# Performance work log

Hardware: AMD Instinct MI355X
Metric: run time of the kernel (lower is better)

The kernel has to match this reference:

```python
import jax, jax.numpy as jnp
from jax import lax
import numpy as np

D_MODEL = 1024
BATCH = 8
SEQ = 2048
DEPTH = 2
DEC_BATCH = 128
DEC_SEQ = 1

CHUNK = 128
D_CM = D_MODEL
CM_GROUPS = 8
CM_GROUP_DIM = D_CM // CM_GROUPS
EXPAND = 2
D_INNER = EXPAND * D_MODEL
SSD_HEAD_DIM = 64
SSD_HEADS = D_INNER // SSD_HEAD_DIM
SSD_GROUPS = 4
SSD_STATE = 128
CONV_K = 4
CONV_DIM = D_INNER + 2 * SSD_GROUPS * SSD_STATE
D_FF = ((8 * D_MODEL + 3 * 256 - 1) // (3 * 256)) * 256
IN_COLS = 2 * D_CM + D_INNER + CONV_DIM + SSD_HEADS + 2 * D_MODEL
ALPHA = (2 * DEPTH) ** 0.25
BETA = (8 * DEPTH) ** -0.25
LN_EPS = 1e-5


def layer_norm(x, g, b):
    xf = x.astype(jnp.float32)
    mu = jnp.mean(xf, axis=-1, keepdims=True)
    var = jnp.mean(jnp.square(xf - mu), axis=-1, keepdims=True)
    y = (xf - mu) * lax.rsqrt(var + LN_EPS)
    return (y * g.astype(jnp.float32) + b.astype(jnp.float32)).astype(x.dtype)


def rms_norm(x, g):
    xf = x.astype(jnp.float32)
    y = xf * lax.rsqrt(jnp.mean(jnp.square(xf), axis=-1, keepdims=True) + LN_EPS)
    return (y * g.astype(jnp.float32)).astype(x.dtype)


def causal_dwconv(xp, w, b):
    L = xp.shape[1] - CONV_K + 1
    out = b
    for k in range(CONV_K):
        out = out + xp[:, k:k + L] * w[k]
    return out


def chunk_spatial_mix(v, w_s, b_s):
    Bsz, L, _ = v.shape
    ch = min(CHUNK, L)
    nc = L // ch
    mask = jnp.tril(jnp.ones((ch, ch), dtype=bool))
    w = jnp.where(mask[None], w_s[:, :ch, :ch], 0.0).astype(v.dtype)
    bias = b_s[:, :ch].astype(v.dtype)
    v4 = v.reshape(Bsz, nc, ch, CM_GROUPS, CM_GROUP_DIM)
    out = jnp.einsum('gij,bcjgd->bcigd', w, v4) + bias.T[None, None, :, :, None]
    return out.reshape(Bsz, L, D_CM)


def ssd_scan(x, dt, a, bm, cm, h0):
    Bsz, L, H, P = x.shape
    G, N = SSD_GROUPS, SSD_STATE
    E = H // G
    ch = min(CHUNK, L)
    nc = L // ch
    f32 = jnp.float32
    xdt = (x.astype(f32) * dt[..., None]).reshape(Bsz, nc, ch, G, E, P)
    bmf = bm.astype(f32).reshape(Bsz, nc, ch, G, N)
    cmf = cm.astype(f32).reshape(Bsz, nc, ch, G, N)
    acum = jnp.cumsum((dt * a).reshape(Bsz, nc, ch, G, E), axis=2)
    seg = acum[:, :, :, None] - acum[:, :, None, :]
    causal = jnp.tril(jnp.ones((ch, ch), dtype=bool))[None, None, :, :, None, None]
    lmat = jnp.exp(jnp.where(causal, seg, -jnp.inf))
    cb = jnp.einsum('bclgn,bcsgn->bclsg', cmf, bmf)
    y_diag = jnp.einsum('bclsg,bclsge,bcsgep->bclgep', cb, lmat, xdt)
    decay_to_end = jnp.exp(acum[:, :, -1:] - acum)
    chunk_states = jnp.einsum('bclgn,bclge,bclgep->bcgepn', bmf, decay_to_end, xdt)
    chunk_decay = jnp.exp(acum[:, :, -1])

    def step(h, inp):
        dec, st = inp
        return h * dec[..., None, None] + st, h

    h_init = h0.astype(f32).reshape(Bsz, G, E, P, N)
    h_last, h_prev = lax.scan(step, h_init,
                              (jnp.moveaxis(chunk_decay, 1, 0), jnp.moveaxis(chunk_states, 1, 0)))
    y_off = jnp.einsum('bclgn,bclge,cbgepn->bclgep', cmf, jnp.exp(acum), h_prev)
    y = (y_diag + y_off).reshape(Bsz, L, H, P).astype(x.dtype)
    return y, h_last.reshape(Bsz, H, P, N)


def block(x, c, conv_buf, h0, lp):
    Bsz, L, _ = x.shape
    mod = jax.nn.silu(c) @ lp['w_ada'] + lp['b_ada']
    sh1, sc1, g1, sh2, sc2, g2 = jnp.split(mod[:, None, :], 6, axis=-1)
    h = x * (1 + sc1) + sh1
    proj = h @ lp['w_in']
    cuts = np.cumsum([D_CM, D_CM, D_INNER, CONV_DIM, SSD_HEADS, D_MODEL]).tolist()
    u, v, z, xbc, dt_raw, gate_cm, gate_ssd = jnp.split(proj, cuts, axis=-1)

    u = jax.nn.gelu(u, approximate=False)
    v = layer_norm(jax.nn.gelu(v, approximate=False), lp['ln_v_g'], lp['ln_v_b'])
    out_cm = u * chunk_spatial_mix(v, lp['w_spatial'], lp['b_spatial'])

    xbc_full = jnp.concatenate([conv_buf.astype(xbc.dtype), xbc], axis=1)
    new_conv = xbc_full[:, xbc_full.shape[1] - (CONV_K - 1):]
    xbc_c = jax.nn.silu(causal_dwconv(xbc_full, lp['conv_w'], lp['conv_b']))
    xs, bm, cmat = jnp.split(xbc_c, [D_INNER, D_INNER + SSD_GROUPS * SSD_STATE], axis=-1)
    xs = xs.reshape(Bsz, L, SSD_HEADS, SSD_HEAD_DIM)
    bm = bm.reshape(Bsz, L, SSD_GROUPS, SSD_STATE)
    cmat = cmat.reshape(Bsz, L, SSD_GROUPS, SSD_STATE)
    dt = jax.nn.softplus((dt_raw + lp['dt_bias']).astype(jnp.float32))
    a = -jnp.exp(lp['a_log'].astype(jnp.float32))
    y, h_last = ssd_scan(xs, dt, a, bm, cmat, h0)
    y = y + lp['d_skip'][:, None] * xs
    y = rms_norm(y.reshape(Bsz, L, D_INNER) * jax.nn.silu(z), lp['ssd_norm_w'])

    merged = (jax.nn.sigmoid(gate_cm + lp['b_gate'][:D_MODEL]) * (out_cm @ lp['w_cm_br'])
              + jax.nn.sigmoid(gate_ssd + lp['b_gate'][D_MODEL:]) * (y @ lp['w_ssd_br']))
    x = layer_norm(ALPHA * x + g1 * (merged @ lp['w_o']), lp['ln1_g'], lp['ln1_b'])

    h2 = x * (1 + sc2) + sh2
    ffn = (jax.nn.silu(h2 @ lp['w_ffn_gate']) * (h2 @ lp['w_ffn_up'])) @ lp['w_ffn_down']
    x = layer_norm(ALPHA * x + g2 * ffn, lp['ln2_g'], lp['ln2_b'])
    return x, new_conv, h_last.astype(h0.dtype), v


def setup_inputs(seed: int = 0) -> dict:
    key = jax.random.key(seed)
    ks = iter(jax.random.split(key, 40))
    f32 = jnp.float32

    def nrm(shape, s):
        return jax.random.normal(next(ks), shape, f32) * s

    dt0 = jnp.exp(jax.random.uniform(next(ks), (DEPTH, SSD_HEADS), f32,
                                     np.log(1e-3).astype(np.float32), np.log(1e-1).astype(np.float32)))
    return {
        'x_prompt': nrm((BATCH, SEQ, D_MODEL), 1.0),
        'x_sample': nrm((DEC_BATCH, DEC_SEQ, D_MODEL), 1.0),
        'state_ssd': nrm((DEPTH, DEC_BATCH, SSD_HEADS, SSD_HEAD_DIM, SSD_STATE), 0.1),
        'state_conv': nrm((DEPTH, DEC_BATCH, CONV_K - 1, CONV_DIM), 1.0),
        'c_prompt': nrm((BATCH, D_MODEL), 1.0),
        'c_sample': nrm((DEC_BATCH, D_MODEL), 1.0),
        'w_ada': nrm((DEPTH, D_MODEL, 6 * D_MODEL), 0.5 * D_MODEL ** -0.5),
        'b_ada': nrm((DEPTH, 6 * D_MODEL), 0.02),
        'w_in': nrm((DEPTH, D_MODEL, IN_COLS), D_MODEL ** -0.5),
        'b_gate': nrm((DEPTH, 2 * D_MODEL), 0.02),
        'ln_v_g': 1.0 + nrm((DEPTH, D_CM), 0.02),
        'ln_v_b': nrm((DEPTH, D_CM), 0.02),
        'w_spatial': nrm((DEPTH, CM_GROUPS, CHUNK, CHUNK), 0.5 * CHUNK ** -0.5),
        'b_spatial': 1.0 + nrm((DEPTH, CM_GROUPS, CHUNK), 0.02),
        'conv_w': nrm((DEPTH, CONV_K, CONV_DIM), CONV_K ** -0.5),
        'conv_b': nrm((DEPTH, CONV_DIM), 0.02),
        'dt_bias': dt0 + jnp.log(-jnp.expm1(-dt0)),
        'a_log': jnp.log(jax.random.uniform(next(ks), (DEPTH, SSD_HEADS), f32, 1.0, 16.0)),
        'd_skip': 1.0 + nrm((DEPTH, SSD_HEADS), 0.02),
        'ssd_norm_w': 1.0 + nrm((DEPTH, D_INNER), 0.02),
        'w_cm_br': nrm((DEPTH, D_CM, D_MODEL), D_CM ** -0.5),
        'w_ssd_br': nrm((DEPTH, D_INNER, D_MODEL), D_INNER ** -0.5),
        'w_o': nrm((DEPTH, D_MODEL, D_MODEL), BETA * D_MODEL ** -0.5),
        'ln1_g': 1.0 + nrm((DEPTH, D_MODEL), 0.02),
        'ln1_b': nrm((DEPTH, D_MODEL), 0.02),
        'w_ffn_gate': nrm((DEPTH, D_MODEL, D_FF), D_MODEL ** -0.5),
        'w_ffn_up': nrm((DEPTH, D_MODEL, D_FF), D_MODEL ** -0.5),
        'w_ffn_down': nrm((DEPTH, D_FF, D_MODEL), BETA * D_FF ** -0.5),
        'ln2_g': 1.0 + nrm((DEPTH, D_MODEL), 0.02),
        'ln2_b': nrm((DEPTH, D_MODEL), 0.02),
    }


def reference(x_prompt, x_sample, state_ssd, state_conv, c_prompt, c_sample,
              w_ada, b_ada, w_in, b_gate, ln_v_g, ln_v_b, w_spatial, b_spatial,
              conv_w, conv_b, dt_bias, a_log, d_skip, ssd_norm_w, w_cm_br, w_ssd_br,
              w_o, ln1_g, ln1_b, w_ffn_gate, w_ffn_up, w_ffn_down, ln2_g, ln2_b):
    def layer_params(i):
        return {'w_ada': w_ada[i], 'b_ada': b_ada[i], 'w_in': w_in[i], 'b_gate': b_gate[i],
                'ln_v_g': ln_v_g[i], 'ln_v_b': ln_v_b[i], 'w_spatial': w_spatial[i],
                'b_spatial': b_spatial[i], 'conv_w': conv_w[i], 'conv_b': conv_b[i],
                'dt_bias': dt_bias[i], 'a_log': a_log[i], 'd_skip': d_skip[i],
                'ssd_norm_w': ssd_norm_w[i], 'w_cm_br': w_cm_br[i], 'w_ssd_br': w_ssd_br[i],
                'w_o': w_o[i], 'ln1_g': ln1_g[i], 'ln1_b': ln1_b[i], 'w_ffn_gate': w_ffn_gate[i],
                'w_ffn_up': w_ffn_up[i], 'w_ffn_down': w_ffn_down[i], 'ln2_g': ln2_g[i],
                'ln2_b': ln2_b[i]}

    xp = x_prompt
    conv0_p = jnp.zeros((BATCH, CONV_K - 1, CONV_DIM), x_prompt.dtype)
    h0_p = jnp.zeros((BATCH, SSD_HEADS, SSD_HEAD_DIM, SSD_STATE), state_ssd.dtype)
    conv_p, ssd_p = [], []
    xs = x_sample
    conv_s, ssd_s, v_s = [], [], []
    for i in range(DEPTH):
        lp = layer_params(i)
        xp, cp, hp, _ = block(xp, c_prompt, conv0_p, h0_p, lp)
        conv_p.append(cp)
        ssd_p.append(hp)
        xs, cs, hs, vs = block(xs, c_sample, state_conv[i], state_ssd[i], lp)
        conv_s.append(cs)
        ssd_s.append(hs)
        v_s.append(vs)
    return (xp, xs, jnp.stack(ssd_p), jnp.stack(conv_p), jnp.stack(ssd_s), jnp.stack(conv_s), jnp.stack(v_s))
```

## Files before the change

### kernel.hip

```cpp
#include <hip/hip_runtime.h>
#include <hip/hip_cooperative_groups.h>
#include <cstdio>
namespace cg = cooperative_groups;

#ifndef REP_W
#define REP_W 1
#define REP_G1 1
#define REP_C 1
#define REP_S1 1
#define REP_S3 1
#define REP_G2 1
#define REP_G4 1
#endif
#ifndef MK_ONE_LAUNCH
#define MK_ONE_LAUNCH 1
#endif

typedef unsigned short bf16_t;
typedef short bf16x8 __attribute__((ext_vector_type(8)));
typedef float f32x16 __attribute__((ext_vector_type(16)));
typedef float f32x4 __attribute__((ext_vector_type(4)));
typedef unsigned u32x4 __attribute__((ext_vector_type(4)));

constexpr int DM = 1024, NB = 8, SEQ = 2048, MPR = NB * SEQ, NS = 128, MT = MPR + NS;
// ... 28 lines not shown
__device__ __forceinline__ unsigned pk2(float lo, float hi) { unsigned r; asm("v_cvt_pk_bf16_f32 %0, %1, %2" : "=v"(r) : "v"(lo), "v"(hi)); return r; }
__device__ __forceinline__ bf16_t f2bf(float f) { return (bf16_t)(pk2(f, 0.f) & 0xffffu); }
__device__ __forceinline__ float lo16(unsigned u) { return __uint_as_float(u << 16); }
__device__ __forceinline__ float hi16(unsigned u) { return __uint_as_float(u & 0xffff0000u); }
__device__ __forceinline__ float sigmoid_f(float x) { return __builtin_amdgcn_rcpf(1.f + __builtin_amdgcn_exp2f(x * -1.44269504089f)); }
__device__ __forceinline__ float silu_f(float x) { return x * sigmoid_f(x); }
__device__ __forceinline__ float gelu_f(float v) {
    const float av = fabsf(v), t = __builtin_amdgcn_rcpf(av * 0.2316418882f + 1.0f);
    float q = t * 0.5307027145f + (-0.7265760135f); q = q * t + 0.7107068705f; q = q * t + (-0.142248368f); q = q * t + 0.127414796f; q = q * t;
    const float e = __builtin_amdgcn_exp2f((v * v) * (-0.72134752044f));
    const float m = v * (q * e);
    return v < 0.f ? m : v - m;
}
typedef float f32x2 __attribute__((ext_vector_type(2)));
__device__ __forceinline__ f32x2 gelu_pk2(float a, float b) { return (f32x2){gelu_f(a), gelu_f(b)}; }
__device__ __forceinline__ float softplus_f(float x) { return fmaxf(x, 0.f) + __logf(1.f + __expf(-fabsf(x))); }
__device__ __forceinline__ int modrow(int m) { return m < MPR ? (m >> 11) : (NB + m - MPR); }
__device__ __forceinline__ float wave_sum(float v) {
#pragma unroll
    for (int o = 32; o > 0; o >>= 1) v += __shfl_xor(v, o);
    return v;
}

__device__ __forceinline__ int tidx() { int t = threadIdx.x & 255; asm volatile("" : "+v"(t)); return t; }
__device__ __forceinline__ int vhalf() { return __builtin_amdgcn_readfirstlane((int)(threadIdx.x >> 8)); }
__device__ __forceinline__ int bidx() { int b = 2 * blockIdx.x + vhalf(); asm volatile("" : "+s"(b)); return b; }
__device__ __forceinline__ int vgrid() { return 2 * gridDim.x; }

__device__ __forceinline__ void gemm_mainloop(f32x16 (&acc)[2][2], const bf16_t* __restrict__ A, int lda, const bf16_t* __restrict__ Bt, int ldb,
                                              int K, int m0, int n0, bf16_t* smem) {
    const int tid = tidx(), lane = tid & 63, wave = tid >> 6, wm = wave >> 1, wn = wave & 1;
    const int lr = tid >> 3, lc = (tid & 7) * 8;
    const bf16_t* Ap = A + (size_t)(m0 + lr) * lda + lc;
    const bf16_t* Bp = Bt + (size_t)(n0 + lr) * ldb + lc;
    u32x4 ra0, ra1, ra2, ra3, rb0, rb1, rb2, rb3, sa0, sa1, sa2, sa3, sb0, sb1, sb2, sb3;
#define G_LOAD(A0, A1, A2, A3, B0, B1, B2, B3, koff)                                           \
    A0 = *(const u32x4*)(Ap + (koff)); A1 = *(const u32x4*)(Ap + (size_t)32 * lda + (koff));   \
    A2 = *(const u32x4*)(Ap + (size_t)64 * lda + (koff)); A3 = *(const u32x4*)(Ap + (size_t)96 * lda + (koff)); \
    B0 = *(const u32x4*)(Bp + (koff)); B1 = *(const u32x4*)(Bp + (size_t)32 * ldb + (koff));   \
    B2 = *(const u32x4*)(Bp + (size_t)64 * ldb + (koff)); B3 = *(const u32x4*)(Bp + (size_t)96 * ldb + (koff));
#define G_STORE(D, A0, A1, A2, A3, B0, B1, B2, B3)                                    \
    *(u32x4*)((D) + lr * GS + lc) = A0; *(u32x4*)((D) + (lr + 32) * GS + lc) = A1;    \
    *(u32x4*)((D) + (lr + 64) * GS + lc) = A2; *(u32x4*)((D) + (lr + 96) * GS + lc) = A3; \
    *(u32x4*)((D) + GT + lr * GS + lc) = B0; *(u32x4*)((D) + GT + (lr + 32) * GS + lc) = B1; \
    *(u32x4*)((D) + GT + (lr + 64) * GS + lc) = B2; *(u32x4*)((D) + GT + (lr + 96) * GS + lc) = B3;
#define G_COMPUTE(S)                                                                                                       \
    _Pragma("unroll") for (int ks = 0; ks < 4; ++ks) {                                                                     \
        const bf16x8 af0 = *(const bf16x8*)((S) + aoff + ks * 16), af1 = *(const bf16x8*)((S) + aoff + 32 * GS + ks * 16); \
        const bf16x8 bf0 = *(const bf16x8*)((S) + boff + ks * 16), bf1 = *(const bf16x8*)((S) + boff + 32 * GS + ks * 16); \
        acc[0][0] = __builtin_amdgcn_mfma_f32_32x32x16_bf16(bf0, af0, acc[0][0], 0, 0, 0);                                 \
        acc[0][1] = __builtin_amdgcn_mfma_f32_32x32x16_bf16(bf1, af0, acc[0][1], 0, 0, 0);                                 \
        acc[1][0] = __builtin_amdgcn_mfma_f32_32x32x16_bf16(bf0, af1, acc[1][0], 0, 0, 0);                                 \
        acc[1][1] = __builtin_amdgcn_mfma_f32_32x32x16_bf16(bf1, af1, acc[1][1], 0, 0, 0);                                 \
    }
    const int nk = K >> 6;
    const int aoff = (wm * 64 + (lane & 31)) * GS + (lane >> 5) * 8;
    const int boff = GT + (wn * 64 + (lane & 31)) * GS + (lane >> 5) * 8;
    G_LOAD(ra0, ra1, ra2, ra3, rb0, rb1, rb2, rb3, 0)
    { const int k1 = (nk > 1) ? 64 : 0; G_LOAD(sa0, sa1, sa2, sa3, sb0, sb1, sb2, sb3, k1) }
    __syncthreads();
    G_STORE(smem, ra0, ra1, ra2, ra3, rb0, rb1, rb2, rb3)
    __syncthreads();
    bf16_t* S0 = smem; bf16_t* S1 = smem + 2 * GT;
    for (int kt = 0; kt < nk; kt += 2) {
        { const int kn = (kt + 2 < nk ? kt + 2 : nk - 1) * 64; G_LOAD(ra0, ra1, ra2, ra3, rb0, rb1, rb2, rb3, kn) }
        G_COMPUTE(S0)
        if (kt + 1 < nk) { G_STORE(S1, sa0, sa1, sa2, sa3, sb0, sb1, sb2, sb3) }
        __syncthreads();
        if (kt + 1 >= nk) break;
        { const int kn = (kt + 3 < nk ? kt + 3 : nk - 1) * 64; G_LOAD(sa0, sa1, sa2, sa3, sb0, sb1, sb2, sb3, kn) }
        G_COMPUTE(S1)
        if (kt + 2 < nk) { G_STORE(S0, ra0, ra1, ra2, ra3, rb0, rb1, rb2, rb3) }
        __syncthreads();
    }
#undef G_LOAD
#undef G_STORE
#undef G_COMPUTE
}

#define ZERO_ACC(acc)                                      \
    _Pragma("unroll") for (int _i = 0; _i < 2; ++_i)       \
        _Pragma("unroll") for (int _j = 0; _j < 2; ++_j)   \
            _Pragma("unroll") for (int _r = 0; _r < 16; ++_r) acc[_i][_j][_r] = 0.f;

#define EPI_BEGIN(acc, m0, n0)                                                                                     \
    {                                                                                                              \
        const int _lane = tidx() & 63, _wave = tidx() >> 6;                                              \
        _Pragma("unroll") for (int _mi = 0; _mi < 2; ++_mi) {                                                      \
            const int row = (m0) + (_wave >> 1) * 64 + _mi * 32 + (_lane & 31);                                    \
            _Pragma("unroll") for (int _ni = 0; _ni < 2; ++_ni) _Pragma("unroll") for (int _q = 0; _q < 4; ++_q) { \
                const int col = (n0) + (_wave & 1) * 64 + _ni * 32 + _q * 8 + (_lane >> 5) * 4;                    \
                float v0 = acc[_mi][_ni][4 * _q], v1 = acc[_mi][_ni][4 * _q + 1], v2 = acc[_mi][_ni][4 * _q + 2], v3 = acc[_mi][_ni][4 * _q + 3];
#define EPI_END \
    }           \
    }           \
    }

__device__ __forceinline__ void st_bf4(bf16_t* p, float a, float b, float c, float d) { *(uint2*)p = make_uint2(pk2(a, b), pk2(c, d)); }

__device__ void cvt_tile(const float* __restrict__ src, const float* __restrict__ src2, const float* __restrict__ kscale, bf16_t* __restrict__ dst, int K,
                         int Nsrc, int mode, int tk, int tn, float* tile) {
    const int tid = tidx(), nn = (tid & 15) * 4, kb = tid >> 4;
    const int np = tn * 64 + nn;
    const float* s = src; int n = np; bool valid = true;
    if (mode == 1) { if (np < 7168) n = np; else if (np < 9216) n = np + 32; else if (np < 9248) n = np - 2048; else { valid = false; n = 0; } }
    else if (mode == 2) { const int q = np >> 5, r = np & 31; n = q * 16 + (r & 15); s = (r < 16) ? src : src2; }
    __syncthreads();
#pragma unroll
    for (int i = 0; i < 4; ++i) {
        const int k = tk * 64 + kb + 16 * i;
        float4 v = make_float4(0.f, 0.f, 0.f, 0.f);
        if (valid) { const f32x4 t = __builtin_nontemporal_load((const f32x4*)(s + (size_t)k * Nsrc + n)); v = make_float4(t[0], t[1], t[2], t[3]); }
        if (kscale) { const float sc = kscale[k]; v.x *= sc; v.y *= sc; v.z *= sc; v.w *= sc; }
        float* t = tile + (kb + 16 * i) * 65 + nn;
        t[0] = v.x; t[1] = v.y; t[2] = v.z; t[3] = v.w;
    }
    __syncthreads();
    const int orow = tid >> 2, kc = (tid & 3) * 16;
    unsigned w[8];
#pragma unroll
    for (int j = 0; j < 8; ++j) w[j] = pk2(tile[(kc + 2 * j) * 65 + orow], tile[(kc + 2 * j + 1) * 65 + orow]);
    bf16_t* d = dst + (size_t)(tn * 64 + orow) * K + tk * 64 + kc;
    *(uint4*)d = make_uint4(w[0], w[1], w[2], w[3]);
    *(uint4*)(d + 8) = make_uint4(w[4], w[5], w[6], w[7]);
}

constexpr int CT_IN = 16 * 148, CT_CM = 256, CT_SSD = 32 * 16, CT_O = 256, CT_GU = 16 * 88, CT_D = 44 * 16, CT_ADA = 16 * 96;
constexpr int CT_LAYER = CT_IN + CT_CM + CT_SSD + CT_O + CT_GU + CT_D + CT_ADA;
constexpr int CT_ALL = 2 * CT_LAYER, SC_TASKS = 64;

__device__ void phase_w(const P& p, float* smemf) {
    for (int t = bidx(); t < CT_ALL + SC_TASKS; t += vgrid()) {
        if (t >= CT_ALL) {
            const int base = (t - CT_ALL) * 4096;
#pragma unroll
            for (int i = 0; i < 16; ++i) {
                const int e = base + i * 256 + tidx(), r = e >> 10, k = e & 1023;
                float v = 0.f;
                if (r < NB) v = silu_f(p.c_prompt[r * DM + k]); else if (r < NMOD) v = silu_f(p.c_sample[(r - NB) * DM + k]);
                p.SC[e] = f2bf(v);
            }
            continue;
        }
        const int L = t / CT_LAYER; int r = t % CT_LAYER;
        if (r < CT_IN) { cvt_tile(p.w_in + (size_t)L * DM * 9248, nullptr, nullptr, p.Wt_in + (size_t)L * NIN * DM, DM, 9248, 1, r % 16, r / 16, smemf); continue; }
        r -= CT_IN;
        if (r < CT_CM) { cvt_tile(p.w_cm_br + (size_t)L * DM * DM, nullptr, nullptr, p.Wt_cm + (size_t)L * DM * DM, DM, DM, 0, r % 16, r / 16, smemf); continue; }
        r -= CT_CM;
        if (r < CT_SSD) { cvt_tile(p.w_ssd_br + (size_t)L * DI * DM, nullptr, p.ssd_norm_w + L * DI, p.Wt_ssd + (size_t)L * DM * DI, DI, DM, 0, r % 32, r / 32, smemf); continue; }
        r -= CT_SSD;
        if (r < CT_O) { cvt_tile(p.w_o + (size_t)L * DM * DM, nullptr, nullptr, p.Wt_o + (size_t)L * DM * DM, DM, DM, 0, r % 16, r / 16, smemf); continue; }
        r -= CT_O;
        if (r < CT_GU) { cvt_tile(p.w_ffn_gate + (size_t)L * DM * DFF, p.w_ffn_up + (size_t)L * DM * DFF, nullptr, p.Wt_gu + (size_t)L * 2 * DFF * DM, DM, DFF, 2, r % 16, r / 16, smemf); continue; }
        r -= CT_GU;
        if (r < CT_D) { cvt_tile(p.w_ffn_down + (size_t)L * DFF * DM, nullptr, nullptr, p.Wt_d + (size_t)L * DM * DFF, DFF, DM, 0, r % 44, r / 44, smemf); continue; }
        r -= CT_D;
        cvt_tile(p.w_ada + (size_t)L * DM * 6144, nullptr, nullptr, p.Wt_ada + (size_t)L * 6144 * DM, DM, 6144, 0, r % 16, r / 16, smemf);
    }
}

__device__ void phase_ada(const P& p, bf16_t* smem) {
    for (int t = bidx(); t < 2 * 96; t += vgrid()) {
        const int m0 = (t / 96) * 128, n0 = (t % 96) * 128;
        f32x16 acc[2][2]; ZERO_ACC(acc);
        gemm_mainloop(acc, p.SC, DM, p.Wt_ada, DM, DM, m0, n0, smem);
        EPI_BEGIN(acc, m0, n0)
// ... 222 lines not shown
        if (pn < 4) run<0>(acc, u, wr, wc, fr, fq); else if (pn < 8) run<1>(acc, u, wr, wc, fr, fq); else if (pn < 16) run<2>(acc, u, wr, wc, fr, fq);
        else if (pn < 28) run<3>(acc, u, wr, wc, fr, fq); else if (pn < 32) run<4>(acc, u, wr, wc, fr, fq); else if (pn < 36) run<5>(acc, u, wr, wc, fr, fq);
        else run<6>(acc, u, wr, wc, fr, fq);
    }
};
struct EpiG2a : EpiBaseP {
    __device__ __forceinline__ void operator()(bigacc_t acc, const pg8::Unit& u, int wr, int wc, int fr, int fq) const {
        const P& p = *pp;
        BIGP_LOOP
            const u32x4 gu = *(const u32x4*)(p.GCM + (size_t)row * DM + col);
            st_bf8(p.MRG + (size_t)row * DM + col, va[0] * lo16(gu[0]), va[1] * hi16(gu[0]), va[2] * lo16(gu[1]), va[3] * hi16(gu[1]),
                   vb[0] * lo16(gu[2]), vb[1] * hi16(gu[2]), vb[2] * lo16(gu[3]), vb[3] * hi16(gu[3]));
        BIGP_END
    }
};
struct EpiG2b : EpiBaseP {
    __device__ __forceinline__ void operator()(bigacc_t acc, const pg8::Unit& u, int wr, int wc, int fr, int fq) const {
        const P& p = *pp;
#pragma unroll
        for (int ai = 0; ai < 2; ++ai)
#pragma unroll
            for (int m = 0; m < 4; ++m) {
                const int row = u.pm * 256 + ai * 128 + wr * 64 + m * 16 + fr;
                float s = 0.f;
#pragma unroll
                for (int j = 0; j < 8; ++j) { const float4 x = *(const float4*)(p.SSQ + (size_t)row * NH + 4 * j); s += x.x + x.y + x.z + x.w; }
                const float rstd = rsqrtf(s * (1.f / 2048.f) + EPS);
#pragma unroll
                for (int bj = 0; bj < 2; ++bj) {
                    const int col = u.pn * 256 + bj * 128 + wc * 32 + 8 * fq;
                    const f32x4 va = acc[ai][bj][m][0], vb = acc[ai][bj][m][1];
                    const u32x4 gu = *(const u32x4*)(p.GSSD + (size_t)row * DM + col);
                    const u32x4 pr = *(const u32x4*)(p.MRG + (size_t)row * DM + col);
                    st_bf8(p.MRG + (size_t)row * DM + col, lo16(pr[0]) + va[0] * rstd * lo16(gu[0]), hi16(pr[0]) + va[1] * rstd * hi16(gu[0]), lo16(pr[1]) + va[2] * rstd * lo16(gu[1]),
                           hi16(pr[1]) + va[3] * rstd * hi16(gu[1]), lo16(pr[2]) + vb[0] * rstd * lo16(gu[2]), hi16(pr[2]) + vb[1] * rstd * hi16(gu[2]),
                           lo16(pr[3]) + vb[2] * rstd * lo16(gu[3]), hi16(pr[3]) + vb[3] * rstd * hi16(gu[3]));
                }
            }
    }
};
struct EpiG3 : EpiBase {
    __device__ __forceinline__ void operator()(bigacc_t acc, const pg8::Unit& u, int wr, int wc, int fr, int fq) const {
        const P& p = *pp;
        BIG_LOOP
            const float* xr = (L == 0) ? p.x_prompt + (size_t)row * DM : p.XB + (size_t)row * DM;
            epi_res(p, L, row, col, v0, v1, v2, v3, xr, 2048);
        BIG_END
    }
};
struct EpiG5 : EpiBase {
    __device__ __forceinline__ void operator()(bigacc_t acc, const pg8::Unit& u, int wr, int wc, int fr, int fq) const {
        const P& p = *pp;
        BIG_LOOP epi_res(p, L, row, col, v0, v1, v2, v3, p.XB + (size_t)row * DM, 5120); BIG_END
    }
};
struct EpiG4 : EpiBase {
    __device__ __forceinline__ void operator()(bigacc_t acc, const pg8::Unit& u, int wr, int wc, int fr, int fq) const {
        const P& p = *pp;
#pragma unroll
        for (int ai = 0; ai < 2; ++ai)
#pragma unroll
            for (int m = 0; m < 4; ++m) {
                const int row = u.pm * 256 + ai * 128 + wr * 64 + m * 16 + fr;
#pragma unroll
                for (int bj = 0; bj < 2; ++bj) {
                    const int fc = 16 * (u.pn * 8 + bj * 4 + wc) + 4 * fq;
                    const f32x4 gt = acc[ai][bj][m][0], up = acc[ai][bj][m][1];
                    st_bf4(p.GU + (size_t)row * DFF + fc, silu_f(gt[0]) * up[0], silu_f(gt[1]) * up[1], silu_f(gt[2]) * up[2], silu_f(gt[3]) * up[3]);
                }
            }
    }
};
template <class Epi> __device__ __forceinline__ void big_gemm(const P& p, int L, const bf16_t* A, const bf16_t* Bt, int N, int K, unsigned char* smem_raw) {
    pg8::Gemm g; g.A = A; g.Bt = Bt; g.M = MPR; g.N = N; g.K = K;
    int cwg = blockIdx.x; asm volatile("" : "+s"(cwg));
    pg8::StaticOrder S; S.init(MPR, N, gridDim.x, cwg);
    Epi E; E.pp = &p; E.L = L;
    pg8::gemm_phase(( PG8_LAS unsigned char*)smem_raw, g, S, E);
}

#define SMALL_G1(R) EPI_BEGIN(acc, m0, n0) epi_g1<R>(p, L, row, col, v0, v1, v2, v3); EPI_END
__device__ void phase_g1(const P& p, int L, bf16_t* smem, unsigned char* smem_raw) {
    const bf16_t* W = p.Wt_in + (size_t)L * NIN * DM;
    big_gemm<EpiG1>(p, L, p.H, W, 9216, DM, smem_raw);
    for (int t = bidx(); t < 74; t += vgrid()) {
        const int nt = t < 73 ? t : 72, m0 = MPR, n0 = nt * 128;
        f32x16 acc[2][2]; ZERO_ACC(acc);
        gemm_mainloop(acc, p.H, DM, W, DM, DM, m0, n0, smem);
        if (nt < 8) { SMALL_G1(0) } else if (nt < 16) { SMALL_G1(1) } else if (nt < 32) { SMALL_G1(2) } else if (nt < 56) { SMALL_G1(3) }
        else if (nt < 64) { SMALL_G1(4) } else if (nt < 72) { SMALL_G1(5) } else { SMALL_G1(6) }
    }
    for (int t = (bidx() + vgrid() - 128) % vgrid(); t < 128; t += vgrid()) {
        const int m0 = t * 128, n0 = 72 * 128;
        f32x16 acc[2][2]; ZERO_ACC(acc);
        gemm_mainloop(acc, p.H, DM, W, DM, DM, m0, n0, smem);
        SMALL_G1(6)
    }
}

__device__ __forceinline__ void unpack8(const uint4 u, float (&f)[8]) {
    f[0] = lo16(u.x); f[1] = hi16(u.x); f[2] = lo16(u.y); f[3] = hi16(u.y); f[4] = lo16(u.z); f[5] = hi16(u.z); f[6] = lo16(u.w); f[7] = hi16(u.w);
}
__device__ void phase_c(const P& p, int L) {
    const int nth = vgrid() * THREADS, gt = bidx() * THREADS + tidx();
    const float* cw = p.conv_w + (size_t)L * 4 * CD;
    const float* cb = p.conv_b + (size_t)L * CD;
    for (int it = gt; it < (MPR / 16) * 384; it += nth) {
        const int rb = it / 384, j0 = (it % 384) * 8;
        const int mb = rb * 16, t0 = mb & (SEQ - 1), b = mb >> 11;
        float w[4][8], bias[8], h0[8], h1[8], h2[8];
#pragma unroll
        for (int k = 0; k < 4; ++k) { const float4 a = *(const float4*)(cw + k * CD + j0), c = *(const float4*)(cw + k * CD + j0 + 4);
            w[k][0] = a.x; w[k][1] = a.y; w[k][2] = a.z; w[k][3] = a.w; w[k][4] = c.x; w[k][5] = c.y; w[k][6] = c.z; w[k][7] = c.w; }
        { const float4 a = *(const float4*)(cb + j0), c = *(const float4*)(cb + j0 + 4); bias[0] = a.x; bias[1] = a.y; bias[2] = a.z; bias[3] = a.w; bias[4] = c.x; bias[5] = c.y; bias[6] = c.z; bias[7] = c.w; }
        if (t0 == 0) {
#pragma unroll
            for (int e = 0; e < 8; ++e) { h0[e] = 0.f; h1[e] = 0.f; h2[e] = 0.f; }
        } else {
            unpack8(*(const uint4*)(p.XBC + (size_t)(mb - 3) * CD + j0), h0);
            unpack8(*(const uint4*)(p.XBC + (size_t)(mb - 2) * CD + j0), h1);
            unpack8(*(const uint4*)(p.XBC + (size_t)(mb - 1) * CD + j0), h2);
        }
        uint4 xr16[16];
#pragma unroll
        for (int r = 0; r < 16; ++r) xr16[r] = *(const uint4*)(p.XBC + (size_t)(mb + r) * CD + j0);
#pragma unroll
        for (int r = 0; r < 16; ++r) {
            const int m = mb + r;
            float x[8], o[8];
            unpack8(xr16[r], x);
#pragma unroll
            for (int e = 0; e < 8; ++e) { o[e] = silu_f(bias[e] + w[0][e] * h0[e] + w[1][e] * h1[e] + w[2][e] * h2[e] + w[3][e] * x[e]); h0[e] = h1[e]; h1[e] = h2[e]; h2[e] = x[e]; }
            *(uint4*)(p.XC + (size_t)m * CD + j0) = make_uint4(pk2(o[0], o[1]), pk2(o[2], o[3]), pk2(o[4], o[5]), pk2(o[6], o[7]));
            const int tt = t0 + r;
            if (tt >= SEQ - 3) {
                float* d = p.out + O3 + ((size_t)(L * NB + b) * 3 + (tt - (SEQ - 3))) * CD + j0;
                *(float4*)d = make_float4(x[0], x[1], x[2], x[3]); *(float4*)(d + 4) = make_float4(x[4], x[5], x[6], x[7]);
            }
        }
    }
    for (int it = gt; it < NS * 384; it += nth) {
        const int b = it / 384, j0 = (it % 384) * 8, m = MPR + b;
        const float* sc = p.state_conv + ((size_t)(L * NS + b) * 3) * CD + j0;
        float* oc = p.out + O5 + ((size_t)(L * NS + b) * 3) * CD + j0;
        float x[8], o[8];
        unpack8(*(const uint4*)(p.XBC + (size_t)m * CD + j0), x);
#pragma unroll
        for (int e = 0; e < 8; ++e) {
            const float a0 = sc[e], a1 = sc[CD + e], a2 = sc[2 * CD + e];
            o[e] = silu_f(cb[j0 + e] + cw[j0 + e] * a0 + cw[CD + j0 + e] * a1 + cw[2 * CD + j0 + e] * a2 + cw[3 * CD + j0 + e] * x[e]);
            oc[e] = a1; oc[CD + e] = a2; oc[2 * CD + e] = x[e];
        }
        *(uint4*)(p.XC + (size_t)m * CD + j0) = make_uint4(pk2(o[0], o[1]), pk2(o[2], o[3]), pk2(o[4], o[5]), pk2(o[6], o[7]));
    }
    const int lane = tidx() & 63, gw = gt >> 6, nw = nth >> 6;
    for (int m0 = 4 * gw; m0 < MPR; m0 += 4 * nw) {
        float vv[4][16], s4[4], q4[4], mu4[4];
#pragma unroll
        for (int r = 0; r < 4; ++r) {
            const uint4 ua = *(const uint4*)(p.VG + (size_t)(m0 + r) * DM + lane * 8), ub = *(const uint4*)(p.VG + (size_t)(m0 + r) * DM + 512 + lane * 8);
            unpack8(ua, *(float(*)[8])&vv[r][0]); unpack8(ub, *(float(*)[8])&vv[r][8]);
        }
#pragma unroll
        for (int r = 0; r < 4; ++r) { s4[r] = 0.f;
#pragma unroll
            for (int e = 0; e < 16; ++e) s4[r] += vv[r][e]; }
#pragma unroll
        for (int o = 32; o > 0; o >>= 1) {
#pragma unroll
            for (int r = 0; r < 4; ++r) s4[r] += __shfl_xor(s4[r], o); }
#pragma unroll
        for (int r = 0; r < 4; ++r) { mu4[r] = s4[r] * (1.f / 1024.f); q4[r] = 0.f;
#pragma unroll
            for (int e = 0; e < 16; ++e) { const float d = vv[r][e] - mu4[r]; q4[r] += d * d; } }
#pragma unroll
        for (int o = 32; o > 0; o >>= 1) {
#pragma unroll
            for (int r = 0; r < 4; ++r) q4[r] += __shfl_xor(q4[r], o); }
        if (lane == 0) {
// ... 302 lines not shown
            for (int j = 0; j < 4; ++j) zr[j] = *(const u32x4*)(zs + 8 * j);
        }
        __syncthreads();
        const float al = fa[l];
        f32x16 acc[2];
#pragma unroll
        for (int i = 0; i < 2; ++i)
#pragma unroll
            for (int r = 0; r < 16; ++r) acc[i][r] = 0.f;
#pragma unroll 2
        for (int ks = 0; ks < 8; ++ks) {
            const bf16x8 cf = *(const bf16x8*)(R1 + 32 * w * TS + frag + ks * 16);
#pragma unroll
            for (int ni = 0; ni < 2; ++ni) {
                const bf16x8 hf = *(const bf16x8*)(R2 + (64 + 32 * ni) * TS + frag + ks * 16);
                acc[ni] = __builtin_amdgcn_mfma_f32_32x32x16_bf16(hf, cf, acc[ni], 0, 0, 0);
            }
        }
        const float el = __expf(al);
#pragma unroll
        for (int i = 0; i < 2; ++i)
#pragma unroll
            for (int r = 0; r < 16; ++r) acc[i][r] *= el;
        int fo = 4 * hl, lrel = (lane & 31) - 4 * hl;
        asm volatile("" : "+v"(fo), "+v"(lrel));
        const float* fab = fa + fo;
#pragma unroll
        for (int sj = 0; sj < 4; ++sj)
            if (sj <= w) {
#pragma unroll
                for (int s2 = 0; s2 < 2; ++s2) {
                    const float4 a0 = *(const float4*)(fab + 32 * sj + 16 * s2), a1 = *(const float4*)(fab + 32 * sj + 16 * s2 + 8);
                    float pv[8] = {cb[sj][8 * s2] * __expf(al - a0.x), cb[sj][8 * s2 + 1] * __expf(al - a0.y), cb[sj][8 * s2 + 2] * __expf(al - a0.z), cb[sj][8 * s2 + 3] * __expf(al - a0.w),
                                   cb[sj][8 * s2 + 4] * __expf(al - a1.x), cb[sj][8 * s2 + 5] * __expf(al - a1.y), cb[sj][8 * s2 + 6] * __expf(al - a1.z), cb[sj][8 * s2 + 7] * __expf(al - a1.w)};
                    if (sj == w) {
#pragma unroll
                        for (int j = 0; j < 8; ++j) pv[j] = (16 * s2 + 8 * (j >> 2) + (j & 3) <= lrel) ? pv[j] : 0.f;
                    }
                    const bf16x8 pf = __builtin_bit_cast(bf16x8, ((u32x4){pk2(pv[0], pv[1]), pk2(pv[2], pv[3]), pk2(pv[4], pv[5]), pk2(pv[6], pv[7])}));
#pragma unroll
                    for (int ni = 0; ni < 2; ++ni) {
                        const bf16_t* xa = R2 + (32 * ni + (lane & 31)) * TS + 32 * sj + 16 * s2 + fo;
                        const uint2 x0 = *(const uint2*)xa, x1 = *(const uint2*)(xa + 8);
                        const bf16x8 xf = __builtin_bit_cast(bf16x8, ((u32x4){x0.x, x0.y, x1.x, x1.y}));
                        acc[ni] = __builtin_amdgcn_mfma_f32_32x32x16_bf16(xf, pf, acc[ni], 0, 0, 0);
                    }
                }
            }
        __syncthreads();
#pragma unroll
        for (int ni = 0; ni < 2; ++ni)
#pragma unroll
            for (int q = 0; q < 4; ++q)
                *(float4*)(Y + l * 68 + 32 * ni + 8 * q + 4 * hl) = make_float4(acc[ni][4 * q], acc[ni][4 * q + 1], acc[ni][4 * q + 2], acc[ni][4 * q + 3]);
        __syncthreads();
        {
            float ssq = 0.f;
            bf16_t* yo = p.YG + (size_t)(m0 + sx) * DI + 64 * h + 32 * xh;
#pragma unroll
            for (int j = 0; j < 4; ++j) {
                const float4 ya = *(const float4*)(Y + sx * 68 + 32 * xh + 8 * j), yb = *(const float4*)(Y + sx * 68 + 32 * xh + 8 * j + 4);
                const float y0 = (ya.x + dsk * lo16(xr[j][0])) * lo16(zr[j][0]), y1 = (ya.y + dsk * hi16(xr[j][0])) * hi16(zr[j][0]);
                const float y2 = (ya.z + dsk * lo16(xr[j][1])) * lo16(zr[j][1]), y3 = (ya.w + dsk * hi16(xr[j][1])) * hi16(zr[j][1]);
                const float y4 = (yb.x + dsk * lo16(xr[j][2])) * lo16(zr[j][2]), y5 = (yb.y + dsk * hi16(xr[j][2])) * hi16(zr[j][2]);
                const float y6 = (yb.z + dsk * lo16(xr[j][3])) * lo16(zr[j][3]), y7 = (yb.w + dsk * hi16(xr[j][3])) * hi16(zr[j][3]);
                *(u32x4*)(yo + 8 * j) = (u32x4){pk2(y0, y1), pk2(y2, y3), pk2(y4, y5), pk2(y6, y7)};
                ssq += y0 * y0 + y1 * y1 + y2 * y2 + y3 * y3 + y4 * y4 + y5 * y5 + y6 * y6 + y7 * y7;
                __builtin_amdgcn_sched_barrier(0);
            }
            ssq += __shfl_xor(ssq, 1);
            if (xh == 0) p.SSQ[(size_t)(m0 + sx) * NH + h] = ssq;
            if (e8 < 7) { warm = wx[0][0] ^ wx[1][0] ^ wh[0][0] ^ wh[1][0]; if (warm == 0x9e3779b9u && p.ph_hi < 0) p.SSQ[0] = 0.f; }
        }
    }
#undef S3_PREFETCH
}
__device__ void phase_s3(const P& p, int L, bf16_t* smem) {
    for (int t = bidx(); t < NB * NCK * 4; t += vgrid()) ssdout_task(p, L, t, smem);
}

__device__ void phase_g2(const P& p, int L, bf16_t* smem, unsigned char* smem_raw) {
    big_gemm<EpiG2a>(p, L, p.OCM, p.Wt_cm + (size_t)L * DM * DM, DM, DM, smem_raw);
    big_gemm<EpiG2b>(p, L, p.YG, p.Wt_ssd + (size_t)L * DM * DI, DM, DI, smem_raw);
    for (int t = bidx(); t < 8; t += vgrid()) {
        const int m0 = MPR, n0 = t * 128;
        f32x16 acc[2][2]; ZERO_ACC(acc);
        gemm_mainloop(acc, p.OCM, DM, p.Wt_cm + (size_t)L * DM * DM, DM, DM, m0, n0, smem);
        EPI_BEGIN(acc, m0, n0)
            const uint2 gu = *(const uint2*)(p.GCM + (size_t)row * DM + col);
            st_bf4(p.MRG + (size_t)row * DM + col, v0 * lo16(gu.x), v1 * hi16(gu.x), v2 * lo16(gu.y), v3 * hi16(gu.y));
        EPI_END
        ZERO_ACC(acc);
        gemm_mainloop(acc, p.YG, DI, p.Wt_ssd + (size_t)L * DM * DI, DI, DI, m0, n0, smem);
        {
            const int lane = tidx() & 63, wave = tidx() >> 6;
#pragma unroll
            for (int mi = 0; mi < 2; ++mi) {
                const int row = m0 + (wave >> 1) * 64 + mi * 32 + (lane & 31);
                float s = 0.f;
#pragma unroll
                for (int j = 0; j < 8; ++j) { const float4 x = *(const float4*)(p.SSQ + (size_t)row * NH + 4 * j); s += x.x + x.y + x.z + x.w; }
                const float rstd = rsqrtf(s * (1.f / 2048.f) + EPS);
#pragma unroll
                for (int ni = 0; ni < 2; ++ni)
#pragma unroll
                    for (int q = 0; q < 4; ++q) {
                        const int col = n0 + (wave & 1) * 64 + ni * 32 + q * 8 + (lane >> 5) * 4;
                        const uint2 gu = *(const uint2*)(p.GSSD + (size_t)row * DM + col);
                        const uint2 pr = *(const uint2*)(p.MRG + (size_t)row * DM + col);
                        st_bf4(p.MRG + (size_t)row * DM + col, lo16(pr.x) + acc[mi][ni][4 * q] * rstd * lo16(gu.x),
                               hi16(pr.x) + acc[mi][ni][4 * q + 1] * rstd * hi16(gu.x), lo16(pr.y) + acc[mi][ni][4 * q + 2] * rstd * lo16(gu.y),
                               hi16(pr.y) + acc[mi][ni][4 * q + 3] * rstd * hi16(gu.y));
                    }
            }
        }
    }
}

__device__ void phase_g3(const P& p, int L, bf16_t* smem, unsigned char* smem_raw) {
    big_gemm<EpiG3>(p, L, p.MRG, p.Wt_o + (size_t)L * DM * DM, DM, DM, smem_raw);
    for (int t = bidx(); t < 8; t += vgrid()) {
        const int m0 = MPR, n0 = t * 128;
        f32x16 acc[2][2]; ZERO_ACC(acc);
        gemm_mainloop(acc, p.MRG, DM, p.Wt_o + (size_t)L * DM * DM, DM, DM, m0, n0, smem);
        EPI_BEGIN(acc, m0, n0)
            const float* xr = (L == 0) ? p.x_sample + (size_t)(row - MPR) * DM : p.XB + (size_t)row * DM;
            epi_res(p, L, row, col, v0, v1, v2, v3, xr, 2048);
        EPI_END
    }
}

__device__ void phase_ln(const P& p, int L, int which) {
    const int lane = tidx() & 63, gw = (bidx() * THREADS + tidx()) >> 6, nw = (vgrid() * THREADS) >> 6;
    const float* gam = (which == 0 ? p.ln1_g : p.ln2_g) + L * DM;
    const float* bet = (which == 0 ? p.ln1_b : p.ln2_b) + L * DM;
    const bool last = (which == 1 && L == 1);
    constexpr int RW = 4;
    for (int m0 = RW * gw; m0 < MT; m0 += RW * nw) {
        float4 v[RW][4];
#pragma unroll
        for (int r = 0; r < RW; ++r)
#pragma unroll
            for (int j = 0; j < 4; ++j) v[r][j] = *(const float4*)(p.XB + (size_t)(m0 + r) * DM + 256 * j + 4 * lane);
        float s[RW], q[RW], mu[RW], rstd[RW];
#pragma unroll
        for (int r = 0; r < RW; ++r) { s[r] = 0.f;
#pragma unroll
            for (int j = 0; j < 4; ++j) s[r] += v[r][j].x + v[r][j].y + v[r][j].z + v[r][j].w; }
#pragma unroll
        for (int o = 32; o > 0; o >>= 1) {
#pragma unroll
            for (int r = 0; r < RW; ++r) s[r] += __shfl_xor(s[r], o); }
#pragma unroll
        for (int r = 0; r < RW; ++r) { mu[r] = s[r] * (1.f / 1024.f); q[r] = 0.f;
#pragma unroll
            for (int j = 0; j < 4; ++j) { const float a = v[r][j].x - mu[r], b = v[r][j].y - mu[r], c = v[r][j].z - mu[r], d = v[r][j].w - mu[r]; q[r] += a * a + b * b + c * c + d * d; } }
#pragma unroll
        for (int o = 32; o > 0; o >>= 1) {
#pragma unroll
            for (int r = 0; r < RW; ++r) q[r] += __shfl_xor(q[r], o); }
#pragma unroll
        for (int r = 0; r < RW; ++r) rstd[r] = rsqrtf(q[r] * (1.f / 1024.f) + EPS);
#pragma unroll
        for (int r = 0; r < RW; ++r) {
            const int m = m0 + r;
            const float* md = p.mod + (size_t)modrow(m) * MODLD + (which == 0 ? L * 6144 + 3072 : 6144);
            float* orow = last ? (m < MPR ? p.out + O0 + (size_t)m * DM : p.out + O1 + (size_t)(m - MPR) * DM) : p.XB + (size_t)m * DM;
#pragma unroll
            for (int j = 0; j < 4; ++j) {
                const int c = 256 * j + 4 * lane;
                const float4 g = *(const float4*)(gam + c), b = *(const float4*)(bet + c);
                const float4 y = make_float4((v[r][j].x - mu[r]) * rstd[r] * g.x + b.x, (v[r][j].y - mu[r]) * rstd[r] * g.y + b.y, (v[r][j].z - mu[r]) * rstd[r] * g.z + b.z, (v[r][j].w - mu[r]) * rstd[r] * g.w + b.w);
                *(float4*)(orow + c) = y;
                if (!last) {
                    const float4 sh = *(const float4*)(md + c), sc = *(const float4*)(md + 1024 + c);
                    st_bf4(p.H + (size_t)m * DM + c, y.x * (1.f + sc.x) + sh.x, y.y * (1.f + sc.y) + sh.y, y.z * (1.f + sc.z) + sh.z, y.w * (1.f + sc.w) + sh.w);
                }
            }
        }
    }
}

__device__ void phase_g4(const P& p, int L, bf16_t* smem, unsigned char* smem_raw) {
    const bf16_t* W = p.Wt_gu + (size_t)L * 2 * DFF * DM;
    big_gemm<EpiG4>(p, L, p.H, W, 2 * DFF, DM, smem_raw);
    for (int t = (bidx() + vgrid() - 256) % vgrid(); t < 44; t += vgrid()) {
        const int nt = t, m0 = MPR, n0 = nt * 128;
        f32x16 acc[2][2]; ZERO_ACC(acc);
        gemm_mainloop(acc, p.H, DM, W, DM, DM, m0, n0, smem);
        const int lane = tidx() & 63, wave = tidx() >> 6;
#pragma unroll
        for (int mi = 0; mi < 2; ++mi) {
            const int row = m0 + (wave >> 1) * 64 + mi * 32 + (lane & 31);
#pragma unroll
            for (int ni = 0; ni < 2; ++ni)
#pragma unroll
                for (int q = 0; q < 2; ++q) {
                    const int fc = 16 * (nt * 4 + (wave & 1) * 2 + ni) + q * 8 + (lane >> 5) * 4;
                    st_bf4(p.GU + (size_t)row * DFF + fc, silu_f(acc[mi][ni][4 * q]) * acc[mi][ni][8 + 4 * q], silu_f(acc[mi][ni][4 * q + 1]) * acc[mi][ni][8 + 4 * q + 1],
                           silu_f(acc[mi][ni][4 * q + 2]) * acc[mi][ni][8 + 4 * q + 2], silu_f(acc[mi][ni][4 * q + 3]) * acc[mi][ni][8 + 4 * q + 3]);
                }
        }
    }
}

__device__ void phase_g5(const P& p, int L, bf16_t* smem, unsigned char* smem_raw) {
    big_gemm<EpiG5>(p, L, p.GU, p.Wt_d + (size_t)L * DM * DFF, DM, DFF, smem_raw);
    for (int t = bidx(); t < 8; t += vgrid()) {
        const int m0 = MPR, n0 = t * 128;
        f32x16 acc[2][2]; ZERO_ACC(acc);
        gemm_mainloop(acc, p.GU, DFF, p.Wt_d + (size_t)L * DM * DFF, DFF, DFF, m0, n0, smem);
        EPI_BEGIN(acc, m0, n0) epi_res(p, L, row, col, v0, v1, v2, v3, p.XB + (size_t)row * DM, 5120); EPI_END
    }
}

#define XB_TMO      128
#define XB_XCNT(j)  (256  + 64 * (j))
#define XB_XSUB(j)  (1280 + 64 * (j))
#define XB_XGEN(j)  (2304 + 64 * (j))
#define XB_TOP      3328
#define XB_TOPGEN   3392
#define XCD_BAR_WORDS 3456
#define XB_SPIN_CAP (1u << 22)
#define LAS __attribute__((address_space(3)))
__device__ __forceinline__ unsigned xb_ld(unsigned* p)              { return __hip_atomic_load(p, __ATOMIC_RELAXED, __HIP_MEMORY_SCOPE_AGENT); }
__device__ __forceinline__ unsigned xb_add(unsigned* p, unsigned v) { return __hip_atomic_fetch_add(p, v, __ATOMIC_RELAXED, __HIP_MEMORY_SCOPE_AGENT); }
__device__ __forceinline__ unsigned xb_xcc_id() { return (unsigned)__builtin_amdgcn_s_getreg((3 << 11) | 20) & 0xFu; }
#define XB_SPIN(cond, bar) do { unsigned _sp = 0; while (cond) { __builtin_amdgcn_s_sleep(1); \
    if ((++_sp & 255u) == 0u) { if (xb_ld(&(bar)[XB_TMO])) break; if (_sp > XB_SPIN_CAP) { atomicAdd(&(bar)[XB_TMO], 1u); break; } } } } while (0)
struct XcdBarrier { unsigned* bar; unsigned x; volatile LAS unsigned* st; };
__device__ __forceinline__ XcdBarrier xcd_barrier_post(unsigned* bar, volatile LAS unsigned* st) {
    XcdBarrier b; b.bar = bar; b.x = xb_xcc_id(); b.st = st;
    if (threadIdx.x == 0) (void)xb_add(&bar[XB_XCNT(b.x)], 1u);
    return b;
}
__device__ __forceinline__ void xcd_barrier_complete(unsigned* bar, unsigned x, unsigned& nloc, unsigned& nx) {
    const unsigned G = gridDim.x * gridDim.y * gridDim.z;
    unsigned sum, cnt, mine, sp = 0u;
    for (;;) {
        sum = 0u; cnt = 0u; mine = 0u;
#pragma unroll
        for (unsigned j = 0; j < 16; ++j) { const unsigned c = xb_ld(&bar[XB_XCNT(j)]); sum += c; cnt += (c > 0u) ? 1u : 0u; mine = (j == x) ? c : mine; }
        if (sum == G) break;
        __builtin_amdgcn_s_sleep(1);
        if ((++sp & 255u) == 0u) { if (xb_ld(&bar[XB_TMO])) break; if (sp > XB_SPIN_CAP) { atomicAdd(&bar[XB_TMO], 1u); break; } }
    }
    nloc = mine > 0u ? mine : 1u; nx = cnt > 0u ? cnt : 1u;
}
__device__ __forceinline__ void xcd_barrier(const XcdBarrier& b) {
    asm volatile("s_waitcnt vmcnt(0)" ::: "memory");
    __syncthreads();
    int t0 = threadIdx.x; asm volatile("" : "+v"(t0));
    if (t0 == 0) {
        unsigned* bar = b.bar;
        __builtin_amdgcn_s_waitcnt(0);
        unsigned nloc = b.st[0], nx = b.st[1];
        if (nloc == 0u) { xcd_barrier_complete(bar, b.x, nloc, nx); b.st[0] = nloc; b.st[1] = nx; }
        const unsigned old = xb_add(&bar[XB_XSUB(b.x)], 1u);
        const unsigned gen = old / nloc;
        if (old + 1u == (gen + 1u) * nloc) {
            __builtin_amdgcn_fence(__ATOMIC_RELEASE, "agent");
            asm volatile("s_waitcnt vmcnt(0)" ::: "memory");
            const unsigned og = xb_add(&bar[XB_TOP], 1u);
            const unsigned tg = og / nx;
            if (og + 1u == (tg + 1u) * nx) xb_add(&bar[XB_TOPGEN], 1u);
            else XB_SPIN(xb_ld(&bar[XB_TOPGEN]) == tg, bar);
            __builtin_amdgcn_fence(__ATOMIC_ACQUIRE, "agent");
            xb_add(&bar[XB_XGEN(b.x)], 1u);
            asm volatile("s_waitcnt vmcnt(0)" ::: "memory");
        } else {
            XB_SPIN(xb_ld(&bar[XB_XGEN(b.x)]) == gen, bar);
            __builtin_amdgcn_fence(__ATOMIC_ACQUIRE, "agent");
            asm volatile("s_waitcnt vmcnt(0)" ::: "memory");
        }
    }
    __syncthreads();
}

constexpr int N_PHASES = 3 + 2 * 11;
__global__ void __launch_bounds__(BLOCK, 2) fwd_kernel(P p) {
    extern __shared__ __attribute__((aligned(16))) unsigned char smem_raw[];
    bf16_t* smem = (bf16_t*)(smem_raw + vhalf() * HALF_LDS);
    __shared__ uint4 xb_words;
    if (threadIdx.x == 0) xb_words = make_uint4(0u, 0u, 0u, 0u);
    __syncthreads();
    const XcdBarrier xb = xcd_barrier_post(p.bar, (volatile LAS unsigned*)&xb_words);
    phase_w(p, (float*)smem);
    if (p.ph_hi < 0) cg::this_grid().sync();
    xcd_barrier(xb);
    for (int ph = 1; ph < p.ph_hi; ++ph) {
        if (ph == 1) phase_ada(p, smem);
        else if (ph == 2) phase_e0(p);
        else {
            const int L = (ph - 3) / 11, s = (ph - 3) % 11;
            switch (s) {
// ... 73 lines not shown
```

Before: 3.120 ms.

## Split-K the sample-row tail GEMMs across block halves and fold G1 tail into big GEMM

The small 128-row sample GEMM tails in G2, G3 and G5 are now split along K between the two virtual halves of each workgroup. Partial accumulators are reduced through LDS with two barriers, and only one half runs the epilogue, which shortens the serial critical path of these tails. In G1, the separate tail loop over prompt rows for the last column tile is removed and handled by the big GEMM over the full NIN width, and the sample-row tasks are offset to start on trailing blocks. The change adds LDS traffic and barriers, and it relies on vhalf and HALF_LDS semantics being correct.

```diff
diff --git a/kernel.hip b/kernel.hip
--- a/kernel.hip
+++ b/kernel.hip
@@ -134,6 +134,27 @@
     _Pragma("unroll") for (int _i = 0; _i < 2; ++_i)       \
         _Pragma("unroll") for (int _j = 0; _j < 2; ++_j)   \
             _Pragma("unroll") for (int _r = 0; _r < 16; ++_r) acc[_i][_j][_r] = 0.f;
+
+__device__ __forceinline__ void gemm_ksplit(f32x16 (&acc)[2][2], const bf16_t* __restrict__ A, int lda, const bf16_t* __restrict__ Bt, int ldb, int K, int m0, int n0,
+                                            bf16_t* smem, unsigned char* smem_raw) {
+    const int vh = vhalf(), kh = K >> 1, tid = tidx();
+    gemm_mainloop(acc, A + vh * kh, lda, Bt + vh * kh, ldb, kh, m0, n0, smem);
+    float* red = (float*)(smem_raw + HALF_LDS);
+    if (vh == 1) {
+#pragma unroll
+        for (int b = 0; b < 4; ++b)
+#pragma unroll
+            for (int r = 0; r < 16; ++r) red[(b * 16 + r) * 256 + tid] = acc[b >> 1][b & 1][r];
+    }
+    __syncthreads();
+    if (vh == 0) {
+#pragma unroll
+        for (int b = 0; b < 4; ++b)
+#pragma unroll
+            for (int r = 0; r < 16; ++r) acc[b >> 1][b & 1][r] += red[(b * 16 + r) * 256 + tid];
+    }
+    __syncthreads();
+}
 
 #define EPI_BEGIN(acc, m0, n0)                                                                                     \
     {                                                                                                              \
@@ -522,19 +543,13 @@
 #define SMALL_G1(R) EPI_BEGIN(acc, m0, n0) epi_g1<R>(p, L, row, col, v0, v1, v2, v3); EPI_END
 __device__ void phase_g1(const P& p, int L, bf16_t* smem, unsigned char* smem_raw) {
     const bf16_t* W = p.Wt_in + (size_t)L * NIN * DM;
-    big_gemm<EpiG1>(p, L, p.H, W, 9216, DM, smem_raw);
-    for (int t = bidx(); t < 74; t += vgrid()) {
+    big_gemm<EpiG1>(p, L, p.H, W, NIN, DM, smem_raw);
+    for (int t = (bidx() + vgrid() - 128) % vgrid(); t < 74; t += vgrid()) {
         const int nt = t < 73 ? t : 72, m0 = MPR, n0 = nt * 128;
         f32x16 acc[2][2]; ZERO_ACC(acc);
         gemm_mainloop(acc, p.H, DM, W, DM, DM, m0, n0, smem);
         if (nt < 8) { SMALL_G1(0) } else if (nt < 16) { SMALL_G1(1) } else if (nt < 32) { SMALL_G1(2) } else if (nt < 56) { SMALL_G1(3) }
         else if (nt < 64) { SMALL_G1(4) } else if (nt < 72) { SMALL_G1(5) } else { SMALL_G1(6) }
-    }
-    for (int t = (bidx() + vgrid() - 128) % vgrid(); t < 128; t += vgrid()) {
-        const int m0 = t * 128, n0 = 72 * 128;
-        f32x16 acc[2][2]; ZERO_ACC(acc);
-        gemm_mainloop(acc, p.H, DM, W, DM, DM, m0, n0, smem);
-        SMALL_G1(6)
     }
 }
 
@@ -1003,17 +1018,19 @@
 __device__ void phase_g2(const P& p, int L, bf16_t* smem, unsigned char* smem_raw) {
     big_gemm<EpiG2a>(p, L, p.OCM, p.Wt_cm + (size_t)L * DM * DM, DM, DM, smem_raw);
     big_gemm<EpiG2b>(p, L, p.YG, p.Wt_ssd + (size_t)L * DM * DI, DM, DI, smem_raw);
-    for (int t = bidx(); t < 8; t += vgrid()) {
+    for (int t = blockIdx.x; t < 8; t += gridDim.x) {
         const int m0 = MPR, n0 = t * 128;
         f32x16 acc[2][2]; ZERO_ACC(acc);
-        gemm_mainloop(acc, p.OCM, DM, p.Wt_cm + (size_t)L * DM * DM, DM, DM, m0, n0, smem);
+        gemm_ksplit(acc, p.OCM, DM, p.Wt_cm + (size_t)L * DM * DM, DM, DM, m0, n0, smem, smem_raw);
+        if (vhalf() == 0) {
         EPI_BEGIN(acc, m0, n0)
             const uint2 gu = *(const uint2*)(p.GCM + (size_t)row * DM + col);
             st_bf4(p.MRG + (size_t)row * DM + col, v0 * lo16(gu.x), v1 * hi16(gu.x), v2 * lo16(gu.y), v3 * hi16(gu.y));
         EPI_END
+        }
         ZERO_ACC(acc);
-        gemm_mainloop(acc, p.YG, DI, p.Wt_ssd + (size_t)L * DM * DI, DI, DI, m0, n0, smem);
-        {
+        gemm_ksplit(acc, p.YG, DI, p.Wt_ssd + (size_t)L * DM * DI, DI, DI, m0, n0, smem, smem_raw);
+        if (vhalf() == 0) {
             const int lane = tidx() & 63, wave = tidx() >> 6;
 #pragma unroll
             for (int mi = 0; mi < 2; ++mi) {
@@ -1040,14 +1057,16 @@
 
 __device__ void phase_g3(const P& p, int L, bf16_t* smem, unsigned char* smem_raw) {
     big_gemm<EpiG3>(p, L, p.MRG, p.Wt_o + (size_t)L * DM * DM, DM, DM, smem_raw);
-    for (int t = bidx(); t < 8; t += vgrid()) {
+    for (int t = blockIdx.x; t < 8; t += gridDim.x) {
         const int m0 = MPR, n0 = t * 128;
         f32x16 acc[2][2]; ZERO_ACC(acc);
-        gemm_mainloop(acc, p.MRG, DM, p.Wt_o + (size_t)L * DM * DM, DM, DM, m0, n0, smem);
+        gemm_ksplit(acc, p.MRG, DM, p.Wt_o + (size_t)L * DM * DM, DM, DM, m0, n0, smem, smem_raw);
+        if (vhalf() == 0) {
         EPI_BEGIN(acc, m0, n0)
             const float* xr = (L == 0) ? p.x_sample + (size_t)(row - MPR) * DM : p.XB + (size_t)row * DM;
             epi_res(p, L, row, col, v0, v1, v2, v3, xr, 2048);
         EPI_END
+        }
     }
 }
 
@@ -1127,11 +1146,11 @@
 
 __device__ void phase_g5(const P& p, int L, bf16_t* smem, unsigned char* smem_raw) {
     big_gemm<EpiG5>(p, L, p.GU, p.Wt_d + (size_t)L * DM * DFF, DM, DFF, smem_raw);
-    for (int t = bidx(); t < 8; t += vgrid()) {
+    for (int t = blockIdx.x; t < 8; t += gridDim.x) {
         const int m0 = MPR, n0 = t * 128;
         f32x16 acc[2][2]; ZERO_ACC(acc);
-        gemm_mainloop(acc, p.GU, DFF, p.Wt_d + (size_t)L * DM * DFF, DFF, DFF, m0, n0, smem);
-        EPI_BEGIN(acc, m0, n0) epi_res(p, L, row, col, v0, v1, v2, v3, p.XB + (size_t)row * DM, 5120); EPI_END
+        gemm_ksplit(acc, p.GU, DFF, p.Wt_d + (size_t)L * DM * DFF, DFF, DFF, m0, n0, smem, smem_raw);
+        if (vhalf() == 0) { EPI_BEGIN(acc, m0, n0) epi_res(p, L, row, col, v0, v1, v2, v3, p.XB + (size_t)row * DM, 5120); EPI_END }
     }
 }
 
```

After: 2.961 ms. 5.1% less time.
